# Kernel optimization log

Hardware: AMD Instinct MI355X
Metric: run time of the kernel (lower is better)

Reference implementation:

```python
import math
import jax, jax.numpy as jnp
from jax import lax

D_MODEL = 2048
BATCH = 4
SEQ = 2048
DEPTH = 4
DEC_BATCH = 128
DEC_SEQ = 1

N_MIXERS = 2
N_SG_LAYERS = (DEPTH + 1) // 2
N_SSM_LAYERS = DEPTH // 2
MIX_WIDTH = D_MODEL
XA_HEADS = 4
XA_HEAD_DIM = D_MODEL // 16
XA_WIDTH = XA_HEADS * XA_HEAD_DIM
N_MEM = 256
TOK_WIDTH = MIX_WIDTH - XA_WIDTH
CHUNK = 128
SG_WIDTH = TOK_WIDTH
SG_GROUP_DIM = 128
SG_GROUPS = SG_WIDTH // SG_GROUP_DIM
SSM_WIDTH = TOK_WIDTH
SSM_GROUP_DIM = 16
SSM_GROUPS = SSM_WIDTH // SSM_GROUP_DIM
SSM_STATE = 64
DT_MIN = 1e-3
DT_MAX = 1e-1
D_FF = ((8 * D_MODEL // 3 + 127) // 128) * 128
CONV_W = 3
EPS = 1e-6


def rmsnorm(x, g):
    x32 = x.astype(jnp.float32)
    y = x32 * lax.rsqrt(jnp.mean(x32 * x32, axis=-1, keepdims=True) + EPS)
    return y.astype(x.dtype) * g


def mem_kv(mem, g, w):
    k, v = jnp.split(rmsnorm(mem, g) @ w, 2, axis=-1)
    b, m = mem.shape[0], mem.shape[1]
    return (k.reshape(b, m, XA_HEADS, XA_HEAD_DIM), v.reshape(b, m, XA_HEADS, XA_HEAD_DIM))


def cross_attend(q, k, v):
    b, l = q.shape[0], q.shape[1]
    qh = q.reshape(b, l, XA_HEADS, XA_HEAD_DIM)
    s = jnp.einsum('blhd,bmhd->bhlm', qh, k).astype(jnp.float32) * (XA_HEAD_DIM ** -0.5)
    p = jax.nn.softmax(s, axis=-1).astype(v.dtype)
    o = jnp.einsum('bhlm,bmhd->blhd', p, v)
    return o.reshape(b, l, XA_WIDTH)


def spatial_gate(v, w_s, b_s):
    b, l, w = v.shape
    pad = (-l) % CHUNK
    vp = jnp.pad(v, ((0, 0), (0, pad), (0, 0)))
    n = vp.shape[1] // CHUNK
    vc = vp.reshape(b, n, CHUNK, SG_GROUPS, SG_GROUP_DIM)
    mask = jnp.tril(jnp.ones((CHUNK, CHUNK), dtype=bool))
    wm = jnp.where(mask, w_s, 0)
    s = jnp.einsum('gts,bnsgd->bntgd', wm, vc) + b_s.T[:, :, None]
    return s.reshape(b, n * CHUNK, w)[:, :l]


def sg_mixer(h, w_in, w_out, g_v, w_s, b_s, mk, mv):
    z = h @ w_in
    uv, q = z[..., :2 * SG_WIDTH], z[..., 2 * SG_WIDTH:]
    u, v = jnp.split(jax.nn.gelu(uv), 2, axis=-1)
    v = rmsnorm(v, g_v)
    tok = u * spatial_gate(v, w_s, b_s)
    out = jnp.concatenate([tok, cross_attend(q, mk, mv)], axis=-1) @ w_out
    return out, v


def s5_scan(u, s_re, s_im, lam_re, lam_im, log_dt, b_re, b_im, c_re, c_im, d):
    f = jnp.float32
    dtype = u.dtype
    bsz, l = u.shape[0], u.shape[1]
    lam_re, lam_im = lam_re.astype(f), lam_im.astype(f)
    dt = jnp.exp(log_dt.astype(f))[:, None]
    ar, ai = lam_re * dt, lam_im * dt
    mag = jnp.exp(ar)
    lb_re, lb_im = mag * jnp.cos(ai), mag * jnp.sin(ai)
    nr, ni = lb_re - 1.0, lb_im
    den = lam_re * lam_re + lam_im * lam_im
    k_re = (nr * lam_re + ni * lam_im) / den
    k_im = (ni * lam_re - nr * lam_im) / den
    ug = u.astype(f).reshape(bsz, l, SSM_GROUPS, SSM_GROUP_DIM)
    bu_re = jnp.einsum('blhc,hpc->blhp', ug, b_re.astype(f))
    bu_im = jnp.einsum('blhc,hpc->blhp', ug, b_im.astype(f))
    x_re = k_re * bu_re - k_im * bu_im
    x_im = k_re * bu_im + k_im * bu_re
    a_re = jnp.broadcast_to(lb_re, x_re.shape)
    a_im = jnp.broadcast_to(lb_im, x_im.shape)

    def combine(e1, e2):
        a1r, a1i, b1r, b1i = e1
        a2r, a2i, b2r, b2i = e2
        return (a2r * a1r - a2i * a1i, a2r * a1i + a2i * a1r,
                a2r * b1r - a2i * b1i + b2r, a2r * b1i + a2i * b1r + b2i)

    _, _, h_re, h_im = lax.associative_scan(combine, (a_re, a_im, x_re, x_im), axis=1)
    steps = jnp.arange(1, l + 1, dtype=f)[:, None, None]
    pmag = jnp.exp(ar * steps)
    p_re, p_im = pmag * jnp.cos(ai * steps), pmag * jnp.sin(ai * steps)
    s0r, s0i = s_re.astype(f)[:, None], s_im.astype(f)[:, None]
    h_re = h_re + p_re * s0r - p_im * s0i
    h_im = h_im + p_re * s0i + p_im * s0r
    y = (jnp.einsum('blhp,hcp->blhc', h_re, c_re.astype(f))
         - jnp.einsum('blhp,hcp->blhc', h_im, c_im.astype(f)))
    y = y.reshape(bsz, l, SSM_WIDTH) + d.astype(f) * u.astype(f)
    return y.astype(dtype), h_re[:, -1].astype(s_re.dtype), h_im[:, -1].astype(s_im.dtype)


def ssm_mixer(h, w_in, w_out, lam_re, lam_im, log_dt, b_re, b_im, c_re, c_im, d,
              w_glu, b_glu, mk, mv, s_re, s_im):
    z = h @ w_in
    u, q = z[..., :SSM_WIDTH], z[..., SSM_WIDTH:]
    y, n_re, n_im = s5_scan(u, s_re, s_im, lam_re, lam_im, log_dt, b_re, b_im, c_re, c_im, d)
    y = jax.nn.gelu(y)
    y = y * jax.nn.sigmoid(y @ w_glu + b_glu)
    out = jnp.concatenate([y, cross_attend(q, mk, mv)], axis=-1) @ w_out
    return out, n_re, n_im


def conv_ffn(h, w_up, conv_w, conv_b, w_down, prev):
    a, g = jnp.split(h @ w_up, 2, axis=-1)
    l = a.shape[1]
    full = jnp.concatenate([prev.astype(a.dtype), a], axis=1)
    c = conv_b
    for j in range(CONV_W):
        c = c + conv_w[j] * full[:, j:j + l]
    y = jax.nn.silu(c) * g
    return y @ w_down, full[:, l:]


def trunk(x, mem_k, mem_v, ssm_re, ssm_im, conv_prev, p):
    sg_v, s_re, s_im, conv_new = [], [], [], []
    for i in range(DEPTH):
        j = i // N_MIXERS
        h = rmsnorm(x, p['g_mix'][i])
        if i % N_MIXERS == 0:
            out, v = sg_mixer(h, p['sg_w_in'][j], p['sg_w_out'][j], p['sg_g_v'][j],
                              p['sg_w_s'][j], p['sg_b_s'][j], mem_k[i], mem_v[i])
            sg_v.append(v)
        else:
            out, r, im = ssm_mixer(h, p['ssm_w_in'][j], p['ssm_w_out'][j], p['ssm_lam_re'][j],
                                   p['ssm_lam_im'][j], p['ssm_log_dt'][j], p['ssm_b_re'][j],
                                   p['ssm_b_im'][j], p['ssm_c_re'][j], p['ssm_c_im'][j],
                                   p['ssm_d'][j], p['ssm_w_glu'][j], p['ssm_b_glu'][j],
                                   mem_k[i], mem_v[i], ssm_re[j], ssm_im[j])
            s_re.append(r)
            s_im.append(im)
        x = x + out
        h = rmsnorm(x, p['g_ffn'][i])
        out, c = conv_ffn(h, p['ffn_w_up'][i], p['ffn_conv_w'][i], p['ffn_conv_b'][i],
                          p['ffn_w_down'][i], conv_prev[i])
        conv_new.append(c)
        x = x + out
    return (rmsnorm(x, p['g_final']), jnp.stack(sg_v), jnp.stack(s_re), jnp.stack(s_im),
            jnp.stack(conv_new))


def setup_inputs(seed: int = 0) -> dict:
    key = jax.random.key(seed)
    ks = iter(jax.random.split(key, 48))
    f = jnp.float32

    def nrm(shape, scale):
        return jax.random.normal(next(ks), shape, f) * scale

    def gain(shape):
        return 1.0 + nrm(shape, 0.01)

    lam_im = (jnp.broadcast_to(jnp.pi * jnp.arange(SSM_STATE, dtype=f), (N_SSM_LAYERS, SSM_GROUPS, SSM_STATE))
              + nrm((N_SSM_LAYERS, SSM_GROUPS, SSM_STATE), 0.01))
    return {
        'x_prompt': nrm((BATCH, SEQ, D_MODEL), 1.0),
        'x_sample': nrm((DEC_BATCH, DEC_SEQ, D_MODEL), 1.0),
        'mem_prompt': nrm((BATCH, N_MEM, D_MODEL), 1.0),
        'cache_mem_k': nrm((DEPTH, DEC_BATCH, N_MEM, XA_HEADS, XA_HEAD_DIM), 1.0),
        'cache_mem_v': nrm((DEPTH, DEC_BATCH, N_MEM, XA_HEADS, XA_HEAD_DIM), 1.0),
        'state_ssm_re': nrm((N_SSM_LAYERS, DEC_BATCH, SSM_GROUPS, SSM_STATE), 0.1),
        'state_ssm_im': nrm((N_SSM_LAYERS, DEC_BATCH, SSM_GROUPS, SSM_STATE), 0.1),
        'state_conv': nrm((DEPTH, DEC_BATCH, CONV_W - 1, D_FF), 1.0),
        'g_mix': gain((DEPTH, D_MODEL)),
        'g_ffn': gain((DEPTH, D_MODEL)),
        'g_mem': gain((DEPTH, D_MODEL)),
        'g_final': gain((D_MODEL,)),
        'w_mem_kv': nrm((DEPTH, D_MODEL, 2 * XA_WIDTH), D_MODEL ** -0.5),
        'sg_w_in': nrm((N_SG_LAYERS, D_MODEL, 2 * SG_WIDTH + XA_WIDTH), D_MODEL ** -0.5),
        'sg_w_out': nrm((N_SG_LAYERS, SG_WIDTH + XA_WIDTH, D_MODEL), (SG_WIDTH + XA_WIDTH) ** -0.5),
        'sg_g_v': gain((N_SG_LAYERS, SG_WIDTH)),
        'sg_w_s': nrm((N_SG_LAYERS, SG_GROUPS, CHUNK, CHUNK), CHUNK ** -0.5),
        'sg_b_s': gain((N_SG_LAYERS, SG_GROUPS, CHUNK)),
        'ssm_w_in': nrm((N_SSM_LAYERS, D_MODEL, SSM_WIDTH + XA_WIDTH), D_MODEL ** -0.5),
        'ssm_w_out': nrm((N_SSM_LAYERS, SSM_WIDTH + XA_WIDTH, D_MODEL), (SSM_WIDTH + XA_WIDTH) ** -0.5),
        'ssm_lam_re': -0.5 + nrm((N_SSM_LAYERS, SSM_GROUPS, SSM_STATE), 0.01),
        'ssm_lam_im': lam_im,
        'ssm_log_dt': jax.random.uniform(next(ks), (N_SSM_LAYERS, SSM_GROUPS), f,
                                         math.log(DT_MIN), math.log(DT_MAX)),
        'ssm_b_re': nrm((N_SSM_LAYERS, SSM_GROUPS, SSM_STATE, SSM_GROUP_DIM), (2 * SSM_GROUP_DIM) ** -0.5),
        'ssm_b_im': nrm((N_SSM_LAYERS, SSM_GROUPS, SSM_STATE, SSM_GROUP_DIM), (2 * SSM_GROUP_DIM) ** -0.5),
        'ssm_c_re': nrm((N_SSM_LAYERS, SSM_GROUPS, SSM_GROUP_DIM, SSM_STATE), SSM_STATE ** -0.5),
        'ssm_c_im': nrm((N_SSM_LAYERS, SSM_GROUPS, SSM_GROUP_DIM, SSM_STATE), SSM_STATE ** -0.5),
        'ssm_d': nrm((N_SSM_LAYERS, SSM_WIDTH), 1.0),
        'ssm_w_glu': nrm((N_SSM_LAYERS, SSM_WIDTH, SSM_WIDTH), SSM_WIDTH ** -0.5),
        'ssm_b_glu': nrm((N_SSM_LAYERS, SSM_WIDTH), 0.01),
        'ffn_w_up': nrm((DEPTH, D_MODEL, 2 * D_FF), D_MODEL ** -0.5),
        'ffn_conv_w': nrm((DEPTH, CONV_W, D_FF), CONV_W ** -0.5),
        'ffn_conv_b': nrm((DEPTH, D_FF), 0.01),
        'ffn_w_down': nrm((DEPTH, D_FF, D_MODEL), D_FF ** -0.5),
    }


def reference(x_prompt, x_sample, mem_prompt, cache_mem_k, cache_mem_v, state_ssm_re, state_ssm_im,
              state_conv, g_mix, g_ffn, g_mem, g_final, w_mem_kv, sg_w_in, sg_w_out, sg_g_v, sg_w_s,
              sg_b_s, ssm_w_in, ssm_w_out, ssm_lam_re, ssm_lam_im, ssm_log_dt, ssm_b_re, ssm_b_im,
              ssm_c_re, ssm_c_im, ssm_d, ssm_w_glu, ssm_b_glu, ffn_w_up, ffn_conv_w, ffn_conv_b,
              ffn_w_down):
    p = {'g_mix': g_mix, 'g_ffn': g_ffn, 'g_final': g_final,
         'sg_w_in': sg_w_in, 'sg_w_out': sg_w_out, 'sg_g_v': sg_g_v, 'sg_w_s': sg_w_s, 'sg_b_s': sg_b_s,
         'ssm_w_in': ssm_w_in, 'ssm_w_out': ssm_w_out, 'ssm_lam_re': ssm_lam_re, 'ssm_lam_im': ssm_lam_im,
# ... rest of the reference not shown
```

## Files before the change

kernel.hip:

```cpp
#include <hip/hip_runtime.h>
#include <cstdio>
#include <cstdint>
namespace pg8 {
#define PG8_LAS __attribute__((address_space(3)))
typedef unsigned short bf16_t;
typedef short bf16x8 __attribute__((ext_vector_type(8)));
typedef float f32x4 __attribute__((ext_vector_type(4)));
typedef unsigned u32x4 __attribute__((ext_vector_type(4)));
constexpr int BM = 256, BK = 64, HALF = 128, HTB = HALF * BK * 2  , STAGE_BYTES = 8 * HTB, NXCD = 8, WGM = 8;

__host__ __device__ __forceinline__ int lds_byte(int r, int c) { const int st = (r >> 4) * 2 + (c >> 5), rr = r & 15, cc = c & 31, ob = rr * 64 + cc * 2; return st * 1024 + (ob ^ (((ob >> 9) & 1) << 5)); }
__host__ __device__ __forceinline__ void stage_rc(int b, int& R, int& C) { const int st = b / 1024, sb = b % 1024, swz = sb ^ (((sb >> 9) & 1) << 5); R = (st >> 1) * 16 + swz / 64; C = (st & 1) * 32 + (swz % 64) / 2; }
__host__ __device__ __forceinline__ int perm32(int rho) { const int n = rho >> 4, i = rho & 15; return 8 * (i >> 2) + 4 * n + (i & 3); }

struct Unit { int pm, pn; };
struct Gemm { const bf16_t* A; const bf16_t* Bt; int M, N, K; };

struct StaticOrder {
    int nM, nN, nwg, G, c;
    __host__ __device__ void init(int M, int N, int G_, int c_) { nM = M / BM; nN = N / BM; nwg = nM * nN; G = G_; c = c_; }
    __host__ __device__ bool next(int i, Unit& u) const {
        const long L = (long)i * G + c; if (L >= nwg) return false;
        int wgid = (int)L; { const int q = nwg / NXCD, r = nwg % NXCD, xcd = wgid % NXCD, off = wgid / NXCD; wgid = (xcd < r ? xcd * (q + 1) : r * (q + 1) + (xcd - r) * q) + off; }
        const int nig = WGM * nN, gid = wgid / nig, fm = gid * WGM, gsz = (nM - fm) < WGM ? (nM - fm) : WGM;
// ... 227 lines not shown
constexpr size_t WS_LB16 = WS_LBT + 128 * 1024;
constexpr size_t WS_BBAR = WS_LBT + 1 * MiB;
constexpr size_t WS_XRES = WS_BBAR + 2 * MiB;
constexpr size_t WS_XB = WS_XRES + 66 * MiB;
constexpr size_t WS_MEMB = WS_XB + 33 * MiB;
constexpr size_t WS_MKV = WS_MEMB + 4 * MiB;
constexpr size_t WS_ZU = WS_MKV + 8 * MiB;
constexpr size_t WS_ZV = WS_ZU + 25 * MiB;
constexpr size_t WS_Q = WS_ZV + 25 * MiB;
constexpr size_t WS_MIX = WS_Q + 9 * MiB;
constexpr size_t WS_AG = WS_MIX + 33 * MiB;
constexpr size_t WS_Y = WS_AG + 178 * MiB;
constexpr size_t WS_UH = WS_Y + 89 * MiB;
constexpr size_t WS_YB = WS_UH + 36 * MiB;
constexpr size_t WS_US = WS_YB + 25 * MiB;
constexpr size_t WS_END = WS_US + 1 * MiB;
constexpr int CW_BAR = 4096;
typedef unsigned long long ssq_t;
constexpr size_t CTL_SSX = 64 * 1024;
constexpr size_t CTL_SSV = 704 * 1024;
constexpr size_t CTL_SSMEM = 896 * 1024;
static_assert(CTL_SSX + 9 * MT * 8 <= CTL_SSV && CTL_SSV + 2 * MT * 8 <= CTL_SSMEM && CTL_SSMEM + 8192 <= CTL_ZERO_BYTES, "ctl map");

constexpr int LDS_BYTES = 147456, MISC_OFF = LDS_BYTES - 512;

__device__ __forceinline__ unsigned pk2(float lo, float hi) { return pg8::cvt_pk_bf16(lo, hi); }
__device__ __forceinline__ float bflo(unsigned w) { return __uint_as_float(w << 16); }
__device__ __forceinline__ float bfhi(unsigned w) { return __uint_as_float(w & 0xffff0000u); }
__device__ __forceinline__ float gelu_t(float x) { const float e = __builtin_amdgcn_exp2f(x * (-2.3022082f - 0.10294324f * x * x)); return x * __builtin_amdgcn_rcpf(1.f + e); }
__device__ __forceinline__ float sigmoid_f(float x) { return __builtin_amdgcn_rcpf(1.f + __builtin_amdgcn_exp2f(-1.4426950409f * x)); }
__device__ __forceinline__ ssq_t ss_fix(float v) { return (ssq_t)(long long)(v * 1073741824.0f); }
__device__ __forceinline__ float rstd_of(ssq_t ss, float inv_n) { return rsqrtf((float)ss * (1.0f / 1073741824.0f) * inv_n + EPS); }
__device__ __forceinline__ float wave_sum(float v) {
#pragma unroll
    for (int o = 1; o < 64; o <<= 1) v += __shfl_xor(v, o);
    return v;
}
__device__ __forceinline__ float wave_max(float v) {
#pragma unroll
// ... 39 lines not shown
        for (int ai = 0; ai < 2; ++ai)
#pragma unroll
            for (int m = 0; m < 4; ++m) {
                const int r = row0 + ai * 128 + m * 16; float sq = 0.f;
                float* xp = xres + (size_t)r * D + col0; bf16* bp = xb + (size_t)r * D + col0;
#pragma unroll
                for (int bj = 0; bj < 2; ++bj)
#pragma unroll
                    for (int n = 0; n < 2; ++n) { const int off = bj * 128 + n * 16; const f32x4 o = *(const f32x4*)(xp + off) + acc[ai][bj][m][n]; *(f32x4*)(xp + off) = o; sq += dot4(o);
                        v2u w; w.x = pk2(o[0], o[1]); w.y = pk2(o[2], o[3]); *(v2u*)(bp + off) = w; }
                sq += __shfl_xor(sq, 16); sq += __shfl_xor(sq, 32); if (fq == 0) fadd_atomic(ssn + r, sq);
                asm volatile("" ::: "memory");
            }
    }
};
struct EpiUp {
    static constexpr bool PERM = true, AFTER_DRAIN = false;
    const ssq_t* ss; bf16* ag; float* out; int layer;
    __device__ __forceinline__ void operator()(AccRef acc, const pg8::Unit& u, int wr, int wc, int fr, int fq) const {
        const int row0 = u.pm * 256 + wr * 64 + fr, colt = u.pn * 256 + wc * 32 + 8 * fq;
#pragma unroll
        for (int ai = 0; ai < 2; ++ai)
#pragma unroll
            for (int m = 0; m < 4; ++m) {
                const int r = row0 + ai * 128 + m * 16; const float rs = rstd_of(ss[r], 1.f / 2048.f);
#pragma unroll
                for (int bj = 0; bj < 2; ++bj) {
                    const f32x4 v0 = acc[ai][bj][m][0] * rs, v1 = acc[ai][bj][m][1] * rs; const int c = colt + bj * 128;
                    *(v4u*)(ag + (size_t)r * NUP + c) = pack8(v0, v1);
                    if (c < DFF) {
                        float* o = nullptr;
                        if (r < MP) { const int t = r & (SEQ - 1); if (t >= SEQ - 2) o = out + OFF_CONVP + ((size_t)((layer * 4 + (r >> 11)) * 2 + (t - (SEQ - 2)))) * DFF + c; }
                        else if (r < MREAL) o = out + OFF_CONVS + ((size_t)((layer * MS + (r - MP)) * 2 + 1)) * DFF + c;
                        if (o) { *(f32x4*)o = v0; *(f32x4*)(o + 4) = v1; }
                    }
                }
                asm volatile("" ::: "memory");
            }
    }
};
struct EpiSsmIn {
    static constexpr bool PERM = true, AFTER_DRAIN = false;
    const ssq_t* ss; bf16* uh; float* us; bf16* q;
    __device__ __forceinline__ void operator()(AccRef acc, const pg8::Unit& u, int wr, int wc, int fr, int fq) const {
        const int row0 = u.pm * 256 + wr * 64 + fr, colt = u.pn * 256 + wc * 32 + 8 * fq;
#pragma unroll
        for (int ai = 0; ai < 2; ++ai)
#pragma unroll
            for (int m = 0; m < 4; ++m) {
                const int r = row0 + ai * 128 + m * 16; const float rs = rstd_of(ss[r], 1.f / 2048.f);
#pragma unroll
                for (int bj = 0; bj < 2; ++bj) {
                    const f32x4 v0 = acc[ai][bj][m][0] * rs, v1 = acc[ai][bj][m][1] * rs; const int c = colt + bj * 128;
// ... 65 lines not shown
                    for (int n = 0; n < 2; ++n) { const int c = col0 + bj * 128 + n * 16, li = c >> 10, cc = c & 1023; const f32x4 v = acc[ai][bj][m][n] * rs;
                        *(f32x4*)(out + (cc < 512 ? OFF_MK : OFF_MV) + (size_t)(li * 1024 + r) * 512 + (cc & 511)) = v;
                        v2u w; w.x = pk2(v[0], v[1]); w.y = pk2(v[2], v[3]); *(v2u*)(mkv + (size_t)(li * 1024 + r) * 1024 + cc) = w; }
            }
    }
};
struct ToepOrder {
    int G, c;
    __device__ bool next(int i, pg8::Unit& u) const { const int L = i * G + c; if (L >= 2 * NGRP) return false; const int h = L >> 1; u.pm = 2 * h + (L & 1); u.pn = h; return true; }
    __device__ __forceinline__ void a_ready(const pg8::Unit&) const {}
    __device__ __forceinline__ void done(const pg8::Unit&) const {}
};

constexpr int P0_TLD = 130;
constexpr int P0_T0 = 896, P0_T1 = P0_T0 + 512, P0_T2 = P0_T1 + 512, P0_T3 = P0_T2 + 512, P0_T4 = P0_T3 + 288, P0_T5 = P0_T4 + 5504, P0_T6 = P0_T5 + 2752, P0_NTILES = P0_T6 + 512;
struct P0Desc { const float* W; const float* gn; bf16* WT; int K, N, roff, tile; };
struct Args;
__device__ __forceinline__ P0Desc p0_decode(int t, const float* const* in, unsigned char* wsb) {
    P0Desc d; d.gn = nullptr; d.roff = 0;
    if (t < P0_T0) { const int mi = t / 448; d.tile = t - mi * 448; d.W = in[13] + (size_t)mi * D * SGN; d.gn = in[8] + (2 * mi) * D; d.K = D; d.N = SGN; d.WT = (bf16*)(wsb + WS_WSGIN) + (size_t)mi * SGN * D; }
    else if (t < P0_T1) { t -= P0_T0; const int mi = t >> 8; d.tile = t & 255; d.W = in[18] + (size_t)mi * D * D; d.gn = in[8] + (2 * mi + 1) * D; d.K = D; d.N = D; d.WT = (bf16*)(wsb + WS_WSSMIN) + (size_t)mi * D * D; }
    else if (t < P0_T2) { t -= P0_T1; const int mi = t >> 8; d.tile = t & 255; d.W = in[14] + (size_t)mi * D * D; d.K = D; d.N = D; d.WT = (bf16*)(wsb + WS_WSGOUT) + (size_t)mi * D * D; }
    else if (t < P0_T3) { t -= P0_T2; const int mi = t >> 8; d.tile = t & 255; d.W = in[19] + (size_t)mi * D * D; d.K = D; d.N = D; d.WT = (bf16*)(wsb + WS_WSSMOUT) + (size_t)mi * D * D; }
    else if (t < P0_T4) { t -= P0_T3; const int mi = t / 144; d.tile = t - mi * 144; d.W = in[28] + (size_t)mi * TOKW * TOKW; d.K = TOKW; d.N = TOKW; d.WT = (bf16*)(wsb + WS_WGLU) + (size_t)mi * TOKW * TOKW; }
    else if (t < P0_T5) { t -= P0_T4; const int mi = t / 1376; d.tile = t - mi * 1376; d.W = in[30] + (size_t)mi * D * NUP; d.gn = in[9] + mi * D; d.K = D; d.N = NUP; d.WT = (bf16*)(wsb + WS_WUP) + (size_t)mi * NUP * D; }
    else if (t < P0_T6) { t -= P0_T5; const int mi = t / 688; d.tile = t - mi * 688; d.W = in[33] + (size_t)mi * DFF * D; d.K = DFF; d.N = D; d.WT = (bf16*)(wsb + WS_WDOWN) + (size_t)mi * D * DFF; }
    else { t -= P0_T6; const int mi = t >> 7; d.tile = t & 127; d.W = in[12] + (size_t)mi * D * 1024; d.gn = in[10] + mi * D; d.K = D; d.N = 1024; d.WT = (bf16*)(wsb + WS_WMEM); d.roff = mi * 1024; }
    return d;
}
__device__ __forceinline__ void p0_load(const P0Desc& d, f32x4 (&v)[8], int tid) {
    const int nbn = d.N >> 7, kb = d.tile / nbn, nb = d.tile - kb * nbn; const float* p = d.W + (size_t)((kb << 7) + (tid >> 5)) * d.N + (nb << 7) + (tid & 31) * 4;
#pragma unroll
    for (int it = 0; it < 8; ++it) v[it] = *(const f32x4*)(p + (size_t)(16 * it) * d.N);
}
__device__ __forceinline__ void p0_to_lds(const P0Desc& d, const f32x4 (&v)[8], LAS bf16* T, int tid) {
    const int nbn = d.N >> 7, kb = d.tile / nbn, k0 = kb << 7, kq = tid >> 5, n4 = (tid & 31) * 4;
#pragma unroll
    for (int it = 0; it < 8; ++it) { const int kk = kq + 16 * it; const float g = d.gn ? d.gn[k0 + kk] : 1.f;
        LAS unsigned* p = (LAS unsigned*)(T + kk * P0_TLD + n4); p[0] = pk2(v[it][0] * g, v[it][1] * g); p[1] = pk2(v[it][2] * g, v[it][3] * g); }
}
__device__ __forceinline__ void p0_store(const P0Desc& d, const LAS bf16* T, int tid) {
    const int nbn = d.N >> 7, kb = d.tile / nbn, nb = d.tile - kb * nbn, k0 = kb << 7, n0 = nb << 7;
#pragma unroll
    for (int j = 0; j < 4; ++j) { const int p = tid + 512 * j, n = p >> 4, kg = p & 15; const LAS bf16* s_ = T + (kg * 8) * P0_TLD + n;
        v4u o; o.x = (unsigned)s_[0] | ((unsigned)s_[P0_TLD] << 16); o.y = (unsigned)s_[2 * P0_TLD] | ((unsigned)s_[3 * P0_TLD] << 16);
        o.z = (unsigned)s_[4 * P0_TLD] | ((unsigned)s_[5 * P0_TLD] << 16); o.w = (unsigned)s_[6 * P0_TLD] | ((unsigned)s_[7 * P0_TLD] << 16);
        *(v4u*)(d.WT + (size_t)(d.roff + n0 + n) * d.K + k0 + kg * 8) = o; }
}
__device__ __forceinline__ void p0_row(const float* src, float* dstf, bf16* dstb, ssq_t* ssp, int lane) {
    f32x4 v[8]; float s = 0.f;
#pragma unroll
    for (int j = 0; j < 8; ++j) { v[j] = src ? ((const f32x4*)src)[lane + 64 * j] : (f32x4){0.f, 0.f, 0.f, 0.f}; s += dot4(v[j]); }
    s = wave_sum(s);
#pragma unroll
    for (int j = 0; j < 8; ++j) { if (dstf) ((f32x4*)dstf)[lane + 64 * j] = v[j]; v2u w; w.x = pk2(v[j][0], v[j][1]); w.y = pk2(v[j][2], v[j][3]); ((v2u*)dstb)[lane + 64 * j] = w; }
    if (lane == 0) *ssp = ss_fix(s);
}
// ... 211 lines not shown
    for (int c2 = 0; c2 < 8; ++c2) { const f32x4 t = *(const f32x4*)(bb + c2 * 4); xr += t[0] * u[2 * c2] + t[2] * u[2 * c2 + 1]; xi += t[1] * u[2 * c2] + t[3] * u[2 * c2 + 1]; }
    const size_t si_ = ((size_t)(j * MS + b) * NGRP + h) * 64 + p; const float s0r = st_re[si_], s0i = st_im[si_], lr = lbt_l[(h * 64 + p) * 2], li = lbt_l[(h * 64 + p) * 2 + 1];
    const float hr = lr * s0r - li * s0i + xr, hi = lr * s0i + li * s0r + xi;
    out[OFF_SRS + si_] = hr; out[OFF_SIS + si_] = hi;
    float yv = 0.f;
#pragma unroll
    for (int c = 0; c < 16; ++c) { float t = c_re_l[((size_t)(h * 16 + c)) * 64 + p] * hr - c_im_l[((size_t)(h * 16 + c)) * 64 + p] * hi; t = wave_sum(t); t += d_l[h * 16 + c] * u[c]; yv = (lane == c) ? t : yv; }
    if (lane < 16) yb[(size_t)(MP + b) * TOKW + h * 16 + lane] = (bf16)(pk2(gelu_t(yv), 0.f) & 0xffff);
}

struct SEpiRes {
    float* xres; bf16* xb; ssq_t* ssn;
    __device__ __forceinline__ void operator()(f32x4 v, int m, int c) const {
        const int r = MP + m; float* xp = xres + (size_t)r * D + c; const f32x4 o = *(const f32x4*)xp + v; *(f32x4*)xp = o;
        v2u w; w.x = pk2(o[0], o[1]); w.y = pk2(o[2], o[3]); *(v2u*)(xb + (size_t)r * D + c) = w;
        float sq = dot4(o); sq += __shfl_xor(sq, 1); sq += __shfl_xor(sq, 2); if ((threadIdx.x & 3) == 0) fadd_atomic(ssn + r, sq);
    }
};
struct SEpiSsmIn {
    const ssq_t* ss; float* us; bf16* q;
    __device__ __forceinline__ void operator()(f32x4 v, int m, int c) const {
        const int r = MP + m; v = v * rstd_of(ss[r], 1.f / 2048.f);
        if (c < TOKW) *(f32x4*)(us + (size_t)m * TOKW + c) = v;
        else { v2u w; w.x = pk2(v[0], v[1]); w.y = pk2(v[2], v[3]); *(v2u*)(q + (size_t)r * XAW + (c - TOKW)) = w; }
    }
};
template <class SEpi>
__device__ __forceinline__ void skinny_sample(LAS unsigned char* lds, const bf16* As, const bf16* Bt, int K, const SEpi& E, int blk, int tid) {
    if (blk >= 128) return;
    const int lane = tid & 63, w = __builtin_amdgcn_readfirstlane(tid >> 6), fr = lane & 15, fq = lane >> 4, n0 = blk * 16;
    f32x4 acc[8];
#pragma unroll
    for (int mt = 0; mt < 8; ++mt) acc[mt] = (f32x4){0.f, 0.f, 0.f, 0.f};
    const int nks = K >> 5; const bf16* bp = Bt + (size_t)(n0 + fr) * K + fq * 8; const bf16* ap = As + (size_t)fr * K + fq * 8;
#pragma unroll 2
    for (int ks = w; ks < nks; ks += 8) {
        const bf16x8 bfr = *(const bf16x8*)(bp + ks * 32);
#pragma unroll
        for (int mt = 0; mt < 8; ++mt) { const bf16x8 afr = *(const bf16x8*)(ap + (size_t)(mt * 16) * K + ks * 32); acc[mt] = __builtin_amdgcn_mfma_f32_16x16x32_bf16(bfr, afr, acc[mt], 0, 0, 0); }
    }
    LAS float* red = (LAS float*)lds;
#pragma unroll
    for (int mt = 0; mt < 8; ++mt) *(LAS f32x4*)(red + ((w * 128 + mt * 16 + fr) * 16 + fq * 4)) = acc[mt];
    __syncthreads();
    const int m = tid >> 2, nq = (tid & 3) * 4; f32x4 sum = *(const LAS f32x4*)(red + (m * 16 + nq));
#pragma unroll
    for (int w2 = 1; w2 < 8; ++w2) sum += *(const LAS f32x4*)(red + ((w2 * 128 + m) * 16 + nq));
    E(sum, m, n0 + nq);
    __syncthreads();
}

#define RLX_AGENT __ATOMIC_RELAXED, __HIP_MEMORY_SCOPE_AGENT
struct Args { const float* in[34]; float* out; unsigned char* ws; int lo, hi; };
__global__ void __launch_bounds__(NTHR, 2) trunk_fwd(Args args) {
    extern __shared__ __attribute__((aligned(16))) unsigned char lds_raw[];
    LAS unsigned char* lds = (LAS unsigned char*)lds_raw;
    volatile LAS unsigned* MISC = (volatile LAS unsigned*)(lds + MISC_OFF);
    const int G = gridDim.x, blk = blockIdx.x;
    const Args* ap = &args;
#define ws (ap->ws)
#define out (ap->out)
#define x_prompt (ap->in[0])
#define x_sample (ap->in[1])
// ... 48 lines not shown
#define LB16 ((float*)(ws + WS_LB16))
#define BBART ((float*)(ws + WS_BBAR))
#define XRES ((float*)(ws + WS_XRES))
#define XB ((bf16*)(ws + WS_XB))
#define MEMB ((bf16*)(ws + WS_MEMB))
#define MKV ((bf16*)(ws + WS_MKV))
#define ZU ((bf16*)(ws + WS_ZU))
#define ZV ((bf16*)(ws + WS_ZV))
#define QB ((bf16*)(ws + WS_Q))
#define MIX ((bf16*)(ws + WS_MIX))
#define AG ((bf16*)(ws + WS_AG))
#define YF ((bf16*)(ws + WS_Y))
#define UH ((bf16*)(ws + WS_UH))
#define YB ((bf16*)(ws + WS_YB))
#define US ((float*)(ws + WS_US))
    for (int u = threadIdx.x; u < 128; u += NTHR) MISC[u] = 0u;
    __syncthreads();
    XcdBarrier bar = xcd_barrier_post(ctl + CW_BAR, MISC + 8);
    const int lo = args.lo, hi = args.hi; int ph = 0;
#ifndef PHM
#define PHM 0xFFFFFFFFu
#endif
#ifndef DUPM
#define DUPM 0u
#endif
#define PH_BEGIN(k) if (((PHM >> (k)) & 1u) && ph >= lo && ph < hi) for (int rep_ = 0; rep_ < (((DUPM >> (k)) & 1u) ? 2 : 1); ++rep_) { unsigned z_; asm volatile("s_mov_b32 %0, 0" : "=s"(z_)); const Args* ap = (const Args*)((const char*)&args + z_); int tid = threadIdx.x; asm volatile("" : "+v"(tid)); const int lane = tid & 63, wave = __builtin_amdgcn_readfirstlane(tid >> 6); const int gw = blk * NWAVES + wave, NGW = G * NWAVES, gtid = blk * NTHR + tid, NT = G * NTHR; (void)lane; (void)gw; (void)NGW; (void)gtid; (void)NT;
#define PH_END do { if (ph >= lo && ph + 1 < hi) xcd_barrier(bar); ++ph; } while (0)

    PH_BEGIN(0)
        {
// ... 93 lines not shown
                EpiGlu E{YB, b_glu + j * TOKW, MIX};
                pg8::gemm_phase<EpiGlu, pg8::StaticOrder, true, true>(lds, g, S, E);
            }
            PH_END;
        }
        PH_BEGIN(8)
            const bf16* wo = (li & 1) ? W_SSMOUT + (size_t)j * D * D : W_SGOUT + (size_t)j * D * D;
            pg8::Gemm g{MIX, wo, MP, D, D}; pg8::StaticOrder S; S.init(MP, D, G, blk);
            EpiRes E{XRES, XB, ss_ffn};
            pg8::gemm_phase<EpiRes, pg8::StaticOrder, true, true>(lds, g, S, E);
            SEpiRes SE{XRES, XB, ss_ffn}; skinny_sample(lds, MIX + (size_t)MP * D, wo, D, SE, blk, tid);
        }
        PH_END;
        PH_BEGIN(9)
            pg8::Gemm g{XB, W_UP + (size_t)li * NUP * D, MT, NUP, D}; pg8::StaticOrder S; S.init(MT, NUP, G, blk);
            EpiUp E{ss_ffn, AG, out, li};
            pg8::gemm_phase<EpiUp, pg8::StaticOrder, true, true>(lds, g, S, E);
        }
        PH_END;
        PH_BEGIN(10)
            const float* cw = conv_w + (size_t)li * 3 * DFF; const float* cb = conv_b + (size_t)li * DFF;
#pragma unroll 1
            for (int e = gtid; e < MT * (DFF / 8); e += NT) {
                const int r = e / (DFF / 8), c = (e % (DFF / 8)) * 8;
                const v4u a0w = *(const v4u*)(AG + (size_t)r * NUP + c), gw_ = *(const v4u*)(AG + (size_t)r * NUP + DFF + c);
                float a1[8], a2[8];
                if (r < MP) { const int t = r & (SEQ - 1); v4u w1 = (v4u){0u, 0u, 0u, 0u}, w2 = (v4u){0u, 0u, 0u, 0u};
                    if (t >= 1) w1 = *(const v4u*)(AG + (size_t)(r - 1) * NUP + c); if (t >= 2) w2 = *(const v4u*)(AG + (size_t)(r - 2) * NUP + c);
                    a1[0] = bflo(w1.x); a1[1] = bfhi(w1.x); a1[2] = bflo(w1.y); a1[3] = bfhi(w1.y); a1[4] = bflo(w1.z); a1[5] = bfhi(w1.z); a1[6] = bflo(w1.w); a1[7] = bfhi(w1.w);
                    a2[0] = bflo(w2.x); a2[1] = bfhi(w2.x); a2[2] = bflo(w2.y); a2[3] = bfhi(w2.y); a2[4] = bflo(w2.z); a2[5] = bfhi(w2.z); a2[6] = bflo(w2.w); a2[7] = bfhi(w2.w); }
                else if (r < MREAL) { const int b = r - MP; const float* p2 = st_conv + ((size_t)(li * MS + b) * 2) * DFF + c; const float* p1 = p2 + DFF;
                    const f32x4 x0 = *(const f32x4*)p2, x1 = *(const f32x4*)(p2 + 4), y0 = *(const f32x4*)p1, y1 = *(const f32x4*)(p1 + 4);
                    a2[0] = x0[0]; a2[1] = x0[1]; a2[2] = x0[2]; a2[3] = x0[3]; a2[4] = x1[0]; a2[5] = x1[1]; a2[6] = x1[2]; a2[7] = x1[3];
                    a1[0] = y0[0]; a1[1] = y0[1]; a1[2] = y0[2]; a1[3] = y0[3]; a1[4] = y1[0]; a1[5] = y1[1]; a1[6] = y1[2]; a1[7] = y1[3];
                    float* co = out + OFF_CONVS + ((size_t)(li * MS + b) * 2) * DFF + c; *(f32x4*)co = y0; *(f32x4*)(co + 4) = y1; }
                else {
#pragma unroll
                    for (int i = 0; i < 8; ++i) { a1[i] = 0.f; a2[i] = 0.f; } }
                const float a0[8] = {bflo(a0w.x), bfhi(a0w.x), bflo(a0w.y), bfhi(a0w.y), bflo(a0w.z), bfhi(a0w.z), bflo(a0w.w), bfhi(a0w.w)};
                const float gg[8] = {bflo(gw_.x), bfhi(gw_.x), bflo(gw_.y), bfhi(gw_.y), bflo(gw_.z), bfhi(gw_.z), bflo(gw_.w), bfhi(gw_.w)};
                float yv[8];
#pragma unroll
                for (int h2 = 0; h2 < 2; ++h2) { const f32x4 k0 = *(const f32x4*)(cw + c + 4 * h2), k1 = *(const f32x4*)(cw + DFF + c + 4 * h2), k2 = *(const f32x4*)(cw + 2 * DFF + c + 4 * h2), kb = *(const f32x4*)(cb + c + 4 * h2);
#pragma unroll
                    for (int i = 0; i < 4; ++i) { const int q = 4 * h2 + i; const float cc = kb[i] + k0[i] * a2[q] + k1[i] * a1[q] + k2[i] * a0[q]; yv[q] = cc * sigmoid_f(cc) * gg[q]; } }
                v4u ow; ow.x = pk2(yv[0], yv[1]); ow.y = pk2(yv[2], yv[3]); ow.z = pk2(yv[4], yv[5]); ow.w = pk2(yv[6], yv[7]);
                *(v4u*)(YF + (size_t)r * DFF + c) = ow;
            }
        }
        PH_END;
        PH_BEGIN(11)
            pg8::Gemm g{YF, W_DOWN + (size_t)li * D * DFF, MP, D, DFF}; pg8::StaticOrder S; S.init(MP, D, G, blk);
            EpiRes E{XRES, XB, ss_next};
            pg8::gemm_phase<EpiRes, pg8::StaticOrder, true, true>(lds, g, S, E);
            SEpiRes SE{XRES, XB, ss_next}; skinny_sample(lds, YF + (size_t)MP * DFF, W_DOWN + (size_t)li * D * DFF, DFF, SE, blk, tid);
        }
        PH_END;
    }
    PH_BEGIN(12)
#pragma unroll 1
        for (int r = gw; r < MREAL; r += NGW) {
            const f32x4* xr = (const f32x4*)(XRES + (size_t)r * D); f32x4 v[8]; float s = 0.f;
// ... 62 lines not shown
#undef LB16
#undef BBART
#undef XRES
#undef XB
#undef MEMB
#undef MKV
#undef ZU
#undef ZV
#undef QB
#undef MIX
#undef AG
#undef YF
#undef UH
#undef YB
#undef US
#undef ws
#undef out

#ifndef MK_ONE_LAUNCH
#define MK_ONE_LAUNCH 1
#endif
extern "C" void kernel_launch(void* const* d_in, const int* in_sizes, int n_in, void* d_out, int out_size, void* d_ws, size_t ws_size, hipStream_t stream) {
    static int grid = 0;
    if (grid == 0) {
        if (n_in != 34 || (size_t)out_size != OUT_TOTAL || ws_size < WS_END) { fprintf(stderr, "kernel_launch: unexpected shapes (n_in %d, out %d, ws %zu)\n", n_in, out_size, ws_size); grid = -1; return; }
        int dev = 0, cus = 0;
        if (hipGetDevice(&dev) != hipSuccess || hipDeviceGetAttribute(&cus, hipDeviceAttributeMultiprocessorCount, dev) != hipSuccess) { grid = -1; return; }
        if (hipFuncSetAttribute((const void*)trunk_fwd, hipFuncAttributeMaxDynamicSharedMemorySize, LDS_BYTES) != hipSuccess) { fprintf(stderr, "kernel_launch: hipFuncSetAttribute failed\n"); grid = -1; return; }
        int per_cu = 0;
        if (hipOccupancyMaxActiveBlocksPerMultiprocessor(&per_cu, (const void*)trunk_fwd, NTHR, LDS_BYTES) != hipSuccess || per_cu < 1) fprintf(stderr, "kernel_launch: occupancy query says %d\n", per_cu);
// ... 22 lines not shown
```

Before: 4.488 ms.

## Fuse causal conv and gating into up-projection epilogue with tile-boundary fixup

Permutes the up-projection weight columns so each output tile holds matching value and gate columns. The depthwise causal conv and SiLU gating then run directly in the GEMM epilogue. Previous-row values come from DPP lane shifts and an LDS halo, and tile-boundary rows are stashed to a workspace and fixed in a small follow-up pass. This removes the bf16 write and reread of the full up-projection activation and the separate elementwise conv phase, at the cost of a heavier epilogue and an extra barrier. The skinny sample GEMM is also retiled to 32x32 blocks over 256 workgroups with a wider reduction.

```diff
diff --git a/kernel.hip b/kernel.hip
--- a/kernel.hip
+++ b/kernel.hip
@@ -265,7 +265,9 @@
 constexpr size_t WS_UH = WS_Y + 89 * MiB;
 constexpr size_t WS_YB = WS_UH + 36 * MiB;
 constexpr size_t WS_US = WS_YB + 25 * MiB;
-constexpr size_t WS_END = WS_US + 1 * MiB;
+constexpr size_t WS_FXA = WS_US + 1 * MiB;
+constexpr size_t WS_FXG = WS_FXA + 3 * MiB;
+constexpr size_t WS_END = WS_FXG + 2 * MiB;
 constexpr int CW_BAR = 4096;
 typedef unsigned long long ssq_t;
 constexpr size_t CTL_SSX = 64 * 1024;
@@ -273,7 +275,7 @@
 constexpr size_t CTL_SSMEM = 896 * 1024;
 static_assert(CTL_SSX + 9 * MT * 8 <= CTL_SSV && CTL_SSV + 2 * MT * 8 <= CTL_SSMEM && CTL_SSMEM + 8192 <= CTL_ZERO_BYTES, "ctl map");
 
-constexpr int LDS_BYTES = 147456, MISC_OFF = LDS_BYTES - 512;
+constexpr int LDS_BYTES = 147456, MISC_OFF = LDS_BYTES - 512, HALO_OFF = 131072;
 
 __device__ __forceinline__ unsigned pk2(float lo, float hi) { return pg8::cvt_pk_bf16(lo, hi); }
 __device__ __forceinline__ float bflo(unsigned w) { return __uint_as_float(w << 16); }
@@ -343,29 +345,67 @@
             }
     }
 };
+__device__ __forceinline__ float dpp_f(float old, float src, const int ctrl_sel) {
+    const int o = __builtin_bit_cast(int, old), v = __builtin_bit_cast(int, src); int r;
+    if (ctrl_sel == 0) r = __builtin_amdgcn_update_dpp(o, v, 0x111, 0xf, 0xf, false);
+    else if (ctrl_sel == 1) r = __builtin_amdgcn_update_dpp(o, v, 0x112, 0xf, 0xf, false);
+    else if (ctrl_sel == 2) r = __builtin_amdgcn_update_dpp(o, v, 0x121, 0xf, 0xf, false);
+    else r = __builtin_amdgcn_update_dpp(o, v, 0x122, 0xf, 0xf, false);
+    return __builtin_bit_cast(float, r);
+}
 struct EpiUp {
     static constexpr bool PERM = true, AFTER_DRAIN = false;
-    const ssq_t* ss; bf16* ag; float* out; int layer;
+    const ssq_t* ss; bf16* yf; float* out; const float* stc; const float* cw; const float* cb; float* fxa; float* fxg; LAS float* halo; int layer;
     __device__ __forceinline__ void operator()(AccRef acc, const pg8::Unit& u, int wr, int wc, int fr, int fq) const {
-        const int row0 = u.pm * 256 + wr * 64 + fr, colt = u.pn * 256 + wc * 32 + 8 * fq;
+        const int row0 = u.pm * 256 + wr * 64 + fr, cl = wc * 32 + 8 * fq, c0 = u.pn * 128 + cl;
+        float rs[2][4];
 #pragma unroll
         for (int ai = 0; ai < 2; ++ai)
 #pragma unroll
-            for (int m = 0; m < 4; ++m) {
-                const int r = row0 + ai * 128 + m * 16; const float rs = rstd_of(ss[r], 1.f / 2048.f);
-#pragma unroll
-                for (int bj = 0; bj < 2; ++bj) {
-                    const f32x4 v0 = acc[ai][bj][m][0] * rs, v1 = acc[ai][bj][m][1] * rs; const int c = colt + bj * 128;
-                    *(v4u*)(ag + (size_t)r * NUP + c) = pack8(v0, v1);
-                    if (c < DFF) {
-                        float* o = nullptr;
-                        if (r < MP) { const int t = r & (SEQ - 1); if (t >= SEQ - 2) o = out + OFF_CONVP + ((size_t)((layer * 4 + (r >> 11)) * 2 + (t - (SEQ - 2)))) * DFF + c; }
-                        else if (r < MREAL) o = out + OFF_CONVS + ((size_t)((layer * MS + (r - MP)) * 2 + 1)) * DFF + c;
-                        if (o) { *(f32x4*)o = v0; *(f32x4*)(o + 4) = v1; }
+            for (int m = 0; m < 4; ++m) rs[ai][m] = rstd_of(ss[row0 + ai * 128 + m * 16], 1.f / 2048.f);
+        const bool sample = (u.pm == MP / 256);
+        if (!sample) {
+            if (fr >= 14) {
+#pragma unroll
+                for (int ai = 0; ai < 2; ++ai)
+#pragma unroll
+                    for (int n = 0; n < 2; ++n) *(LAS f32x4*)(halo + ((2 * ai + wr) * 2 + (fr - 14)) * 128 + cl + 4 * n) = acc[ai][0][3][n] * rs[ai][3];
+            }
+            asm volatile("s_waitcnt lgkmcnt(0)" ::: "memory"); __builtin_amdgcn_s_barrier(); asm volatile("" ::: "memory");
+        }
+#pragma unroll
+        for (int n = 0; n < 2; ++n) {
+            const int c = c0 + 4 * n;
+            const f32x4 k0 = *(const f32x4*)(cw + c), k1 = *(const f32x4*)(cw + DFF + c), k2 = *(const f32x4*)(cw + 2 * DFF + c), kb = *(const f32x4*)(cb + c);
+#pragma unroll
+            for (int ai = 0; ai < 2; ++ai) {
+                f32x4 prev = (f32x4){0.f, 0.f, 0.f, 0.f};
+                if (!sample && (ai + wr) > 0 && fr >= 14) prev = *(const LAS f32x4*)(halo + ((2 * ai + wr - 1) * 2 + (fr - 14)) * 128 + cl + 4 * n);
+#pragma unroll
+                for (int m = 0; m < 4; ++m) {
+                    const int r = row0 + ai * 128 + m * 16; const f32x4 a = acc[ai][0][m][n] * rs[ai][m], g = acc[ai][1][m][n] * rs[ai][m];
+                    f32x4 p1, p2;
+                    if (!sample) {
+#pragma unroll
+                        for (int i = 0; i < 4; ++i) { p1[i] = dpp_f(dpp_f(0.f, prev[i], 2), a[i], 0); p2[i] = dpp_f(dpp_f(0.f, prev[i], 3), a[i], 1); }
+                    } else if (r < MREAL) {
+                        const float* sp = stc + ((size_t)(r - MP) * 2) * DFF + c; p2 = *(const f32x4*)sp; p1 = *(const f32x4*)(sp + DFF);
+                        float* co = out + OFF_CONVS + ((size_t)(layer * MS + (r - MP)) * 2) * DFF + c; *(f32x4*)co = p1; *(f32x4*)(co + DFF) = a;
+                    } else { p1 = prev; p2 = prev; }
+                    f32x4 y;
+#pragma unroll
+                    for (int i = 0; i < 4; ++i) { const float cc = kb[i] + k0[i] * p2[i] + k1[i] * p1[i] + k2[i] * a[i]; y[i] = cc * sigmoid_f(cc) * g[i]; }
+                    if (r < MREAL) { v2u w; w.x = pk2(y[0], y[1]); w.y = pk2(y[2], y[3]); *(v2u*)(yf + (size_t)r * DFF + c) = w; }
+                    if (!sample) {
+                        const int lr = ai * 128 + wr * 64 + m * 16 + fr;
+                        if (lr < 2) { *(f32x4*)(fxa + ((size_t)(u.pm * 4 + lr)) * DFF + c) = a; *(f32x4*)(fxg + ((size_t)(u.pm * 2 + lr)) * DFF + c) = g; }
+                        if (lr >= 254) { *(f32x4*)(fxa + ((size_t)(u.pm * 4 + lr - 252)) * DFF + c) = a;
+                            if ((u.pm & 7) == 7) *(f32x4*)(out + OFF_CONVP + ((size_t)((layer * 4 + (u.pm >> 3)) * 2 + (lr - 254))) * DFF + c) = a; }
                     }
+                    prev = a;
                 }
-                asm volatile("" ::: "memory");
-            }
+            }
+        }
     }
 };
 struct EpiSsmIn {
@@ -461,16 +501,16 @@
 
 constexpr int P0_TLD = 130;
 constexpr int P0_T0 = 896, P0_T1 = P0_T0 + 512, P0_T2 = P0_T1 + 512, P0_T3 = P0_T2 + 512, P0_T4 = P0_T3 + 288, P0_T5 = P0_T4 + 5504, P0_T6 = P0_T5 + 2752, P0_NTILES = P0_T6 + 512;
-struct P0Desc { const float* W; const float* gn; bf16* WT; int K, N, roff, tile; };
+struct P0Desc { const float* W; const float* gn; bf16* WT; int K, N, roff, tile, perm; };
 struct Args;
 __device__ __forceinline__ P0Desc p0_decode(int t, const float* const* in, unsigned char* wsb) {
-    P0Desc d; d.gn = nullptr; d.roff = 0;
+    P0Desc d; d.gn = nullptr; d.roff = 0; d.perm = 0;
     if (t < P0_T0) { const int mi = t / 448; d.tile = t - mi * 448; d.W = in[13] + (size_t)mi * D * SGN; d.gn = in[8] + (2 * mi) * D; d.K = D; d.N = SGN; d.WT = (bf16*)(wsb + WS_WSGIN) + (size_t)mi * SGN * D; }
     else if (t < P0_T1) { t -= P0_T0; const int mi = t >> 8; d.tile = t & 255; d.W = in[18] + (size_t)mi * D * D; d.gn = in[8] + (2 * mi + 1) * D; d.K = D; d.N = D; d.WT = (bf16*)(wsb + WS_WSSMIN) + (size_t)mi * D * D; }
     else if (t < P0_T2) { t -= P0_T1; const int mi = t >> 8; d.tile = t & 255; d.W = in[14] + (size_t)mi * D * D; d.K = D; d.N = D; d.WT = (bf16*)(wsb + WS_WSGOUT) + (size_t)mi * D * D; }
     else if (t < P0_T3) { t -= P0_T2; const int mi = t >> 8; d.tile = t & 255; d.W = in[19] + (size_t)mi * D * D; d.K = D; d.N = D; d.WT = (bf16*)(wsb + WS_WSSMOUT) + (size_t)mi * D * D; }
     else if (t < P0_T4) { t -= P0_T3; const int mi = t / 144; d.tile = t - mi * 144; d.W = in[28] + (size_t)mi * TOKW * TOKW; d.K = TOKW; d.N = TOKW; d.WT = (bf16*)(wsb + WS_WGLU) + (size_t)mi * TOKW * TOKW; }
-    else if (t < P0_T5) { t -= P0_T4; const int mi = t / 1376; d.tile = t - mi * 1376; d.W = in[30] + (size_t)mi * D * NUP; d.gn = in[9] + mi * D; d.K = D; d.N = NUP; d.WT = (bf16*)(wsb + WS_WUP) + (size_t)mi * NUP * D; }
+    else if (t < P0_T5) { t -= P0_T4; const int mi = t / 1376; d.tile = t - mi * 1376; d.W = in[30] + (size_t)mi * D * NUP; d.gn = in[9] + mi * D; d.K = D; d.N = NUP; d.WT = (bf16*)(wsb + WS_WUP) + (size_t)mi * NUP * D; d.perm = 1; }
     else if (t < P0_T6) { t -= P0_T5; const int mi = t / 688; d.tile = t - mi * 688; d.W = in[33] + (size_t)mi * DFF * D; d.K = DFF; d.N = D; d.WT = (bf16*)(wsb + WS_WDOWN) + (size_t)mi * D * DFF; }
     else { t -= P0_T6; const int mi = t >> 7; d.tile = t & 127; d.W = in[12] + (size_t)mi * D * 1024; d.gn = in[10] + mi * D; d.K = D; d.N = 1024; d.WT = (bf16*)(wsb + WS_WMEM); d.roff = mi * 1024; }
     return d;
@@ -487,7 +527,7 @@
         LAS unsigned* p = (LAS unsigned*)(T + kk * P0_TLD + n4); p[0] = pk2(v[it][0] * g, v[it][1] * g); p[1] = pk2(v[it][2] * g, v[it][3] * g); }
 }
 __device__ __forceinline__ void p0_store(const P0Desc& d, const LAS bf16* T, int tid) {
-    const int nbn = d.N >> 7, kb = d.tile / nbn, nb = d.tile - kb * nbn, k0 = kb << 7, n0 = nb << 7;
+    const int nbn = d.N >> 7, kb = d.tile / nbn, nb = d.tile - kb * nbn, k0 = kb << 7, n0 = (d.perm ? (nb < 43 ? 2 * nb : 2 * (nb - 43) + 1) : nb) << 7;
 #pragma unroll
     for (int j = 0; j < 4; ++j) { const int p = tid + 512 * j, n = p >> 4, kg = p & 15; const LAS bf16* s_ = T + (kg * 8) * P0_TLD + n;
         v4u o; o.x = (unsigned)s_[0] | ((unsigned)s_[P0_TLD] << 16); o.y = (unsigned)s_[2 * P0_TLD] | ((unsigned)s_[3 * P0_TLD] << 16);
@@ -729,7 +769,7 @@
     __device__ __forceinline__ void operator()(f32x4 v, int m, int c) const {
         const int r = MP + m; float* xp = xres + (size_t)r * D + c; const f32x4 o = *(const f32x4*)xp + v; *(f32x4*)xp = o;
         v2u w; w.x = pk2(o[0], o[1]); w.y = pk2(o[2], o[3]); *(v2u*)(xb + (size_t)r * D + c) = w;
-        float sq = dot4(o); sq += __shfl_xor(sq, 1); sq += __shfl_xor(sq, 2); if ((threadIdx.x & 3) == 0) fadd_atomic(ssn + r, sq);
+        float sq = dot4(o); sq += __shfl_xor(sq, 1); sq += __shfl_xor(sq, 2); sq += __shfl_xor(sq, 4); if ((threadIdx.x & 7) == 0) fadd_atomic(ssn + r, sq);
     }
 };
 struct SEpiSsmIn {
@@ -742,26 +782,32 @@
 };
 template <class SEpi>
 __device__ __forceinline__ void skinny_sample(LAS unsigned char* lds, const bf16* As, const bf16* Bt, int K, const SEpi& E, int blk, int tid) {
-    if (blk >= 128) return;
-    const int lane = tid & 63, w = __builtin_amdgcn_readfirstlane(tid >> 6), fr = lane & 15, fq = lane >> 4, n0 = blk * 16;
-    f32x4 acc[8];
-#pragma unroll
-    for (int mt = 0; mt < 8; ++mt) acc[mt] = (f32x4){0.f, 0.f, 0.f, 0.f};
-    const int nks = K >> 5; const bf16* bp = Bt + (size_t)(n0 + fr) * K + fq * 8; const bf16* ap = As + (size_t)fr * K + fq * 8;
-#pragma unroll 2
+    if (blk >= 256) return;
+    const int lane = tid & 63, w = __builtin_amdgcn_readfirstlane(tid >> 6), fr = lane & 15, fq = lane >> 4, m0 = (blk & 3) * 32, n0 = (blk >> 2) * 32;
+    f32x4 acc[2][2];
+#pragma unroll
+    for (int a = 0; a < 2; ++a)
+#pragma unroll
+        for (int b = 0; b < 2; ++b) acc[a][b] = (f32x4){0.f, 0.f, 0.f, 0.f};
+    const int nks = K >> 5; const bf16* bp = Bt + (size_t)(n0 + fr) * K + fq * 8; const bf16* ap = As + (size_t)(m0 + fr) * K + fq * 8; const size_t r16 = (size_t)16 * K;
+#pragma unroll 4
     for (int ks = w; ks < nks; ks += 8) {
-        const bf16x8 bfr = *(const bf16x8*)(bp + ks * 32);
-#pragma unroll
-        for (int mt = 0; mt < 8; ++mt) { const bf16x8 afr = *(const bf16x8*)(ap + (size_t)(mt * 16) * K + ks * 32); acc[mt] = __builtin_amdgcn_mfma_f32_16x16x32_bf16(bfr, afr, acc[mt], 0, 0, 0); }
+        const bf16x8 b0 = *(const bf16x8*)(bp + ks * 32), b1 = *(const bf16x8*)(bp + r16 + ks * 32), a0 = *(const bf16x8*)(ap + ks * 32), a1 = *(const bf16x8*)(ap + r16 + ks * 32);
+        acc[0][0] = __builtin_amdgcn_mfma_f32_16x16x32_bf16(b0, a0, acc[0][0], 0, 0, 0); acc[0][1] = __builtin_amdgcn_mfma_f32_16x16x32_bf16(b1, a0, acc[0][1], 0, 0, 0);
+        acc[1][0] = __builtin_amdgcn_mfma_f32_16x16x32_bf16(b0, a1, acc[1][0], 0, 0, 0); acc[1][1] = __builtin_amdgcn_mfma_f32_16x16x32_bf16(b1, a1, acc[1][1], 0, 0, 0);
     }
     LAS float* red = (LAS float*)lds;
 #pragma unroll
-    for (int mt = 0; mt < 8; ++mt) *(LAS f32x4*)(red + ((w * 128 + mt * 16 + fr) * 16 + fq * 4)) = acc[mt];
-    __syncthreads();
-    const int m = tid >> 2, nq = (tid & 3) * 4; f32x4 sum = *(const LAS f32x4*)(red + (m * 16 + nq));
-#pragma unroll
-    for (int w2 = 1; w2 < 8; ++w2) sum += *(const LAS f32x4*)(red + ((w2 * 128 + m) * 16 + nq));
-    E(sum, m, n0 + nq);
+    for (int a = 0; a < 2; ++a)
+#pragma unroll
+        for (int b = 0; b < 2; ++b) *(LAS f32x4*)(red + ((w * 32 + a * 16 + fr) * 32 + b * 16 + fq * 4)) = acc[a][b];
+    __syncthreads();
+    if (tid < 256) {
+        const int m = tid >> 3, nq = (tid & 7) * 4; f32x4 sum = *(const LAS f32x4*)(red + (m * 32 + nq));
+#pragma unroll
+        for (int w2 = 1; w2 < 8; ++w2) sum += *(const LAS f32x4*)(red + ((w2 * 32 + m) * 32 + nq));
+        E(sum, m0 + m, n0 + nq);
+    }
     __syncthreads();
 }
 
@@ -840,6 +886,8 @@
 #define UH ((bf16*)(ws + WS_UH))
 #define YB ((bf16*)(ws + WS_YB))
 #define US ((float*)(ws + WS_US))
+#define FXA ((float*)(ws + WS_FXA))
+#define FXG ((float*)(ws + WS_FXG))
     for (int u = threadIdx.x; u < 128; u += NTHR) MISC[u] = 0u;
     __syncthreads();
     XcdBarrier bar = xcd_barrier_post(ctl + CW_BAR, MISC + 8);
@@ -963,38 +1011,24 @@
         PH_END;
         PH_BEGIN(9)
             pg8::Gemm g{XB, W_UP + (size_t)li * NUP * D, MT, NUP, D}; pg8::StaticOrder S; S.init(MT, NUP, G, blk);
-            EpiUp E{ss_ffn, AG, out, li};
+            EpiUp E{ss_ffn, YF, out, st_conv + (size_t)li * MS * 2 * DFF, conv_w + (size_t)li * 3 * DFF, conv_b + (size_t)li * DFF, FXA, FXG, (LAS float*)(lds + HALO_OFF), li};
             pg8::gemm_phase<EpiUp, pg8::StaticOrder, true, true>(lds, g, S, E);
         }
         PH_END;
         PH_BEGIN(10)
             const float* cw = conv_w + (size_t)li * 3 * DFF; const float* cb = conv_b + (size_t)li * DFF;
-#pragma unroll 1
-            for (int e = gtid; e < MT * (DFF / 8); e += NT) {
-                const int r = e / (DFF / 8), c = (e % (DFF / 8)) * 8;
-                const v4u a0w = *(const v4u*)(AG + (size_t)r * NUP + c), gw_ = *(const v4u*)(AG + (size_t)r * NUP + DFF + c);
-                float a1[8], a2[8];
-                if (r < MP) { const int t = r & (SEQ - 1); v4u w1 = (v4u){0u, 0u, 0u, 0u}, w2 = (v4u){0u, 0u, 0u, 0u};
-                    if (t >= 1) w1 = *(const v4u*)(AG + (size_t)(r - 1) * NUP + c); if (t >= 2) w2 = *(const v4u*)(AG + (size_t)(r - 2) * NUP + c);
-                    a1[0] = bflo(w1.x); a1[1] = bfhi(w1.x); a1[2] = bflo(w1.y); a1[3] = bfhi(w1.y); a1[4] = bflo(w1.z); a1[5] = bfhi(w1.z); a1[6] = bflo(w1.w); a1[7] = bfhi(w1.w);
-                    a2[0] = bflo(w2.x); a2[1] = bfhi(w2.x); a2[2] = bflo(w2.y); a2[3] = bfhi(w2.y); a2[4] = bflo(w2.z); a2[5] = bfhi(w2.z); a2[6] = bflo(w2.w); a2[7] = bfhi(w2.w); }
-                else if (r < MREAL) { const int b = r - MP; const float* p2 = st_conv + ((size_t)(li * MS + b) * 2) * DFF + c; const float* p1 = p2 + DFF;
-                    const f32x4 x0 = *(const f32x4*)p2, x1 = *(const f32x4*)(p2 + 4), y0 = *(const f32x4*)p1, y1 = *(const f32x4*)(p1 + 4);
-                    a2[0] = x0[0]; a2[1] = x0[1]; a2[2] = x0[2]; a2[3] = x0[3]; a2[4] = x1[0]; a2[5] = x1[1]; a2[6] = x1[2]; a2[7] = x1[3];
-                    a1[0] = y0[0]; a1[1] = y0[1]; a1[2] = y0[2]; a1[3] = y0[3]; a1[4] = y1[0]; a1[5] = y1[1]; a1[6] = y1[2]; a1[7] = y1[3];
-                    float* co = out + OFF_CONVS + ((size_t)(li * MS + b) * 2) * DFF + c; *(f32x4*)co = y0; *(f32x4*)(co + 4) = y1; }
-                else {
-#pragma unroll
-                    for (int i = 0; i < 8; ++i) { a1[i] = 0.f; a2[i] = 0.f; } }
-                const float a0[8] = {bflo(a0w.x), bfhi(a0w.x), bflo(a0w.y), bfhi(a0w.y), bflo(a0w.z), bfhi(a0w.z), bflo(a0w.w), bfhi(a0w.w)};
-                const float gg[8] = {bflo(gw_.x), bfhi(gw_.x), bflo(gw_.y), bfhi(gw_.y), bflo(gw_.z), bfhi(gw_.z), bflo(gw_.w), bfhi(gw_.w)};
-                float yv[8];
-#pragma unroll
-                for (int h2 = 0; h2 < 2; ++h2) { const f32x4 k0 = *(const f32x4*)(cw + c + 4 * h2), k1 = *(const f32x4*)(cw + DFF + c + 4 * h2), k2 = *(const f32x4*)(cw + 2 * DFF + c + 4 * h2), kb = *(const f32x4*)(cb + c + 4 * h2);
-#pragma unroll
-                    for (int i = 0; i < 4; ++i) { const int q = 4 * h2 + i; const float cc = kb[i] + k0[i] * a2[q] + k1[i] * a1[q] + k2[i] * a0[q]; yv[q] = cc * sigmoid_f(cc) * gg[q]; } }
-                v4u ow; ow.x = pk2(yv[0], yv[1]); ow.y = pk2(yv[2], yv[3]); ow.z = pk2(yv[4], yv[5]); ow.w = pk2(yv[6], yv[7]);
-                *(v4u*)(YF + (size_t)r * DFF + c) = ow;
+            for (int e = gtid; e < 32 * (DFF / 4); e += NT) {
+                const int pm = e / (DFF / 4), c = (e % (DFF / 4)) * 4; if ((pm & 7) == 0) continue;
+                const f32x4 am2 = *(const f32x4*)(FXA + ((size_t)((pm - 1) * 4 + 2)) * DFF + c), am1 = *(const f32x4*)(FXA + ((size_t)((pm - 1) * 4 + 3)) * DFF + c);
+                const f32x4 a0 = *(const f32x4*)(FXA + ((size_t)(pm * 4)) * DFF + c), a1 = *(const f32x4*)(FXA + ((size_t)(pm * 4 + 1)) * DFF + c);
+                const f32x4 g0 = *(const f32x4*)(FXG + ((size_t)(pm * 2)) * DFF + c), g1 = *(const f32x4*)(FXG + ((size_t)(pm * 2 + 1)) * DFF + c);
+                const f32x4 k0 = *(const f32x4*)(cw + c), k1 = *(const f32x4*)(cw + DFF + c), k2 = *(const f32x4*)(cw + 2 * DFF + c), kb = *(const f32x4*)(cb + c);
+                f32x4 y0, y1;
+#pragma unroll
+                for (int i = 0; i < 4; ++i) { const float c0_ = kb[i] + k0[i] * am2[i] + k1[i] * am1[i] + k2[i] * a0[i], c1_ = kb[i] + k0[i] * am1[i] + k1[i] * a0[i] + k2[i] * a1[i];
+                    y0[i] = c0_ * sigmoid_f(c0_) * g0[i]; y1[i] = c1_ * sigmoid_f(c1_) * g1[i]; }
+                v2u w0, w1; w0.x = pk2(y0[0], y0[1]); w0.y = pk2(y0[2], y0[3]); w1.x = pk2(y1[0], y1[1]); w1.y = pk2(y1[2], y1[3]);
+                *(v2u*)(YF + (size_t)(pm * 256) * DFF + c) = w0; *(v2u*)(YF + (size_t)(pm * 256 + 1) * DFF + c) = w1;
             }
         }
         PH_END;
@@ -1087,6 +1121,8 @@
 #undef UH
 #undef YB
 #undef US
+#undef FXA
+#undef FXG
 #undef ws
 #undef out
 
```

Result: faster. 3.909 ms (-12.9%).
